# Kernel optimization log

Hardware: AMD Instinct MI355X
Metric: run time of the kernel (lower is better)

The kernel has to match this reference:

```python
"""Hybrid decoder trunk (Hymba-style parallel head groups).

Each layer: RMSNorm -> ONE combined input projection whose columns are split into
  * S5 diagonal state-space head group (32 channel groups x 16 channels, 64-dim complex
    diagonal state per group, ZOH, associative scan, Re(C x)+D u, GELU + GLU)
  * sliding-window (128) grouped-query attention head group (8 query heads, 2 kv heads,
    head dim 64, learned per-head attention sinks, NoPE, banded 128-blocks)
per-branch RMSNorm, concatenation over head groups, ONE output projection, residual add;
then RMSNorm -> SwiGLU FFN -> residual add; then per-layer input embedding p[i]
projected to D_MODEL and gated by sigmoid(RMSNorm(h) W), residual add. Final RMSNorm.

Inputs: x (BATCH, SEQ, D_MODEL), p (DEPTH, BATCH, SEQ, 256), per-layer weights stacked
along a leading DEPTH axis. Output: (BATCH, SEQ, D_MODEL).
"""
import math
import jax
import jax.numpy as jnp
from jax import lax


D_MODEL = 1024
BATCH = 8
SEQ = 4096
DEPTH = 4

SSM_WIDTH = D_MODEL // 2
SSM_GROUP_WIDTH = 16
N_SSM_GROUPS = SSM_WIDTH // SSM_GROUP_WIDTH
SSM_STATE = 64
HEAD_DIM = 64
N_Q_HEADS = (D_MODEL - SSM_WIDTH) // HEAD_DIM
N_KV_HEADS = 2
GQA_GROUP = N_Q_HEADS // N_KV_HEADS
ATTN_WIDTH = N_Q_HEADS * HEAD_DIM
KV_WIDTH = N_KV_HEADS * HEAD_DIM
IN_WIDTH = SSM_WIDTH + ATTN_WIDTH + 2 * KV_WIDTH
MIX_WIDTH = SSM_WIDTH + ATTN_WIDTH
WINDOW = 128
BLOCK = 128
FFN_HIDDEN = int(math.ceil(8 * D_MODEL / 3 / 256) * 256)
PLE_DIM = 256
RMS_EPS = 1e-6
DT_MIN = 1e-3
DT_MAX = 1e-1


def rms_norm(x, g):
    xf = x.astype(jnp.float32)
    y = xf * lax.rsqrt(jnp.mean(xf * xf, axis=-1, keepdims=True) + RMS_EPS)
    return (y * g.astype(jnp.float32)).astype(x.dtype)


def s5_mixer(u, a_re, a_im, log_dt, b_re, b_im, c_re, c_im, d_skip, w_glu):
    """u: (B, L, SSM_WIDTH) -> (B, L, SSM_WIDTH). Causal diagonal complex SSM."""
    bsz, seq, _ = u.shape
    f32 = jnp.float32
    uf = u.astype(f32).reshape(bsz, seq, N_SSM_GROUPS, SSM_GROUP_WIDTH)
    ar = a_re.astype(f32)
    ai = a_im.astype(f32)
    dt = jnp.exp(log_dt.astype(f32))[:, None]
    mag = jnp.exp(ar * dt)
    lb_re = mag * jnp.cos(ai * dt)
    lb_im = mag * jnp.sin(ai * dt)
    den = ar * ar + ai * ai
    nr = lb_re - 1.0
    ni = lb_im
    f_re = (nr * ar + ni * ai) / den
    f_im = (ni * ar - nr * ai) / den
    br = b_re.astype(f32)
    bi = b_im.astype(f32)
    bb_re = f_re[..., None] * br - f_im[..., None] * bi
    bb_im = f_re[..., None] * bi + f_im[..., None] * br
    bu_re = jnp.einsum('blgh,gph->blgp', uf, bb_re)
    bu_im = jnp.einsum('blgh,gph->blgp', uf, bb_im)
    a_t_re = jnp.broadcast_to(lb_re[None, None], (1, seq, N_SSM_GROUPS, SSM_STATE))
    a_t_im = jnp.broadcast_to(lb_im[None, None], (1, seq, N_SSM_GROUPS, SSM_STATE))

    def combine(e1, e2):
        a1r, a1i, b1r, b1i = e1
        a2r, a2i, b2r, b2i = e2
        return (a2r * a1r - a2i * a1i,
                a2r * a1i + a2i * a1r,
                a2r * b1r - a2i * b1i + b2r,
                a2r * b1i + a2i * b1r + b2i)

    _, _, xr, xi = lax.associative_scan(combine, (a_t_re, a_t_im, bu_re, bu_im), axis=1)
    y = (jnp.einsum('blgp,ghp->blgh', xr, c_re.astype(f32))
         - jnp.einsum('blgp,ghp->blgh', xi, c_im.astype(f32)))
    y = y.reshape(bsz, seq, SSM_WIDTH) + d_skip.astype(f32) * uf.reshape(bsz, seq, SSM_WIDTH)
    y = jax.nn.gelu(y)
    y = y * jax.nn.sigmoid(y @ w_glu.astype(f32))
    return y.astype(u.dtype)


def sliding_window_attention(q, k, v, sinks):
    """q: (B, L, Hq, dh); k, v: (B, L, Hkv, dh); sinks: (Hq,). Causal window WINDOW."""
    bsz, seq, _, dh = q.shape
    nb = seq // BLOCK
    qb = q.reshape(bsz, nb, BLOCK, N_KV_HEADS, GQA_GROUP, dh)
    kb = k.reshape(bsz, nb, BLOCK, N_KV_HEADS, dh)
    vb = v.reshape(bsz, nb, BLOCK, N_KV_HEADS, dh)
    pad = ((0, 0), (1, 0), (0, 0), (0, 0), (0, 0))
    k_prev = jnp.pad(kb, pad)[:, :-1]
    v_prev = jnp.pad(vb, pad)[:, :-1]
    keys = jnp.concatenate([k_prev, kb], axis=2)
    vals = jnp.concatenate([v_prev, vb], axis=2)
    scale = 1.0 / math.sqrt(dh)
    scores = jnp.einsum('bnqhgd,bnkhd->bnhgqk', qb, keys).astype(jnp.float32) * scale
    qpos = jnp.arange(BLOCK)[:, None]
    kpos = jnp.arange(2 * BLOCK)[None, :] - BLOCK
    rel = qpos - kpos
    band = (rel >= 0) & (rel < WINDOW)
    blk = jnp.arange(nb)[:, None, None]
    valid = band[None] & ((blk > 0) | (kpos[None] >= 0))
    scores = jnp.where(valid[None, :, None, None], scores, -jnp.inf)
    sink = sinks.astype(jnp.float32).reshape(N_KV_HEADS, GQA_GROUP)[None, None, :, :, None, None]
    sink = jnp.broadcast_to(sink, scores.shape[:-1] + (1,))
    probs = jax.nn.softmax(jnp.concatenate([scores, sink], axis=-1), axis=-1)[..., :-1]
    out = jnp.einsum('bnhgqk,bnkhd->bnqhgd', probs.astype(v.dtype), vals)
    return out.reshape(bsz, seq, N_Q_HEADS * dh)


def swiglu(h, w_in, w_out):
    gu = h @ w_in
    gate, up = jnp.split(gu, 2, axis=-1)
    return (jax.nn.silu(gate) * up) @ w_out


def setup_inputs(seed: int = 0) -> dict:
    key = jax.random.key(seed)
    ks = jax.random.split(key, 26)
    f32 = jnp.float32

    def nrm(k, shape, scale):
        return jax.random.normal(k, shape, f32) * scale

    def gain(k, shape):
        return 1.0 + 0.02 * jax.random.normal(k, shape, f32)

    G, P, H = N_SSM_GROUPS, SSM_STATE, SSM_GROUP_WIDTH
    n_idx = jnp.arange(P, dtype=f32)
    ssm_a_re = -0.5 + 0.01 * jax.random.normal(ks[3], (DEPTH, G, P), f32)
    ssm_a_im = math.pi * n_idx[None, None, :] + 0.01 * jax.random.normal(ks[4], (DEPTH, G, P), f32)
    ssm_log_dt = jax.random.uniform(ks[5], (DEPTH, G), f32,
                                    math.log(DT_MIN), math.log(DT_MAX))
    return {
        "x": nrm(ks[0], (BATCH, SEQ, D_MODEL), 1.0),
        "p": nrm(ks[1], (DEPTH, BATCH, SEQ, PLE_DIM), 1.0),
        "norm_mix": gain(ks[2], (DEPTH, D_MODEL)),
        "w_in": nrm(ks[6], (DEPTH, D_MODEL, IN_WIDTH), D_MODEL ** -0.5),
        "ssm_a_re": ssm_a_re,
        "ssm_a_im": ssm_a_im,
        "ssm_log_dt": ssm_log_dt,
        "ssm_b_re": nrm(ks[7], (DEPTH, G, P, H), (2 * H) ** -0.5),
        "ssm_b_im": nrm(ks[8], (DEPTH, G, P, H), (2 * H) ** -0.5),
        "ssm_c_re": nrm(ks[9], (DEPTH, G, H, P), (2 * P) ** -0.5),
        "ssm_c_im": nrm(ks[10], (DEPTH, G, H, P), (2 * P) ** -0.5),
        "ssm_d": nrm(ks[11], (DEPTH, SSM_WIDTH), 1.0),
        "ssm_w_glu": nrm(ks[12], (DEPTH, SSM_WIDTH, SSM_WIDTH), SSM_WIDTH ** -0.5),
        "attn_sinks": nrm(ks[13], (DEPTH, N_Q_HEADS), 0.5),
        "norm_ssm_out": gain(ks[14], (DEPTH, SSM_WIDTH)),
        "norm_attn_out": gain(ks[15], (DEPTH, ATTN_WIDTH)),
        "w_out": nrm(ks[16], (DEPTH, MIX_WIDTH, D_MODEL), MIX_WIDTH ** -0.5),
        "norm_ffn": gain(ks[17], (DEPTH, D_MODEL)),
        "w_ffn_in": nrm(ks[18], (DEPTH, D_MODEL, 2 * FFN_HIDDEN), D_MODEL ** -0.5),
        "w_ffn_out": nrm(ks[19], (DEPTH, FFN_HIDDEN, D_MODEL), FFN_HIDDEN ** -0.5),
        "norm_ple": gain(ks[20], (DEPTH, D_MODEL)),
        "w_ple_gate": nrm(ks[21], (DEPTH, D_MODEL, D_MODEL), D_MODEL ** -0.5),
        "w_ple_proj": nrm(ks[22], (DEPTH, PLE_DIM, D_MODEL), PLE_DIM ** -0.5),
        "norm_final": gain(ks[23], (D_MODEL,)),
    }


def reference(x, p, norm_mix, w_in, ssm_a_re, ssm_a_im, ssm_log_dt, ssm_b_re, ssm_b_im,
              ssm_c_re, ssm_c_im, ssm_d, ssm_w_glu, attn_sinks, norm_ssm_out, norm_attn_out,
              w_out, norm_ffn, w_ffn_in, w_ffn_out, norm_ple, w_ple_gate, w_ple_proj,
              norm_final):
    bsz, seq, _ = x.shape
    h = x
    splits = [SSM_WIDTH, SSM_WIDTH + ATTN_WIDTH, SSM_WIDTH + ATTN_WIDTH + KV_WIDTH]
    for i in range(DEPTH):
        hn = rms_norm(h, norm_mix[i])
        proj = hn @ w_in[i]
        u, q, k, v = jnp.split(proj, splits, axis=-1)
        ssm_out = s5_mixer(u, ssm_a_re[i], ssm_a_im[i], ssm_log_dt[i], ssm_b_re[i], ssm_b_im[i],
                           ssm_c_re[i], ssm_c_im[i], ssm_d[i], ssm_w_glu[i])
        attn_out = sliding_window_attention(
            q.reshape(bsz, seq, N_Q_HEADS, HEAD_DIM),
            k.reshape(bsz, seq, N_KV_HEADS, HEAD_DIM),
            v.reshape(bsz, seq, N_KV_HEADS, HEAD_DIM),
            attn_sinks[i])
        mixed = jnp.concatenate([rms_norm(ssm_out, norm_ssm_out[i]),
                                 rms_norm(attn_out, norm_attn_out[i])], axis=-1)
        h = h + mixed @ w_out[i]
        h = h + swiglu(rms_norm(h, norm_ffn[i]), w_ffn_in[i], w_ffn_out[i])
        gate = jax.nn.sigmoid(rms_norm(h, norm_ple[i]) @ w_ple_gate[i])
        h = h + gate * (p[i] @ w_ple_proj[i])
    return rms_norm(h, norm_final)
```

## Files before the change

### kernel.hip

```cpp
#include <hip/hip_runtime.h>
#include <hip/hip_cooperative_groups.h>
#include <cstdio>
#include <cstdint>
namespace cg = cooperative_groups;

#ifndef MK_MULTI
#define MK_MULTI 0
#endif

#ifndef PROBE_REP
#define PROBE_REP 0
#endif
#ifndef PH_MASK
#define PH_MASK 0xFFFF
#endif
#define PH_EN(k) (((PH_MASK) >> (k)) & 1)
#define LAS __attribute__((address_space(3)))
#define GAS __attribute__((address_space(1)))
typedef unsigned short bf16_t;
typedef short bf16x8 __attribute__((ext_vector_type(8)));
typedef short bf16x4 __attribute__((ext_vector_type(4)));
typedef float f32x4 __attribute__((ext_vector_type(4)));
typedef float f32x2 __attribute__((ext_vector_type(2)));
typedef unsigned u32x4 __attribute__((ext_vector_type(4)));
typedef unsigned u32x2 __attribute__((ext_vector_type(2)));

constexpr int DM = 1024, BATCH = 8, SEQ = 4096, DEPTH = 4, MTOK = BATCH * SEQ;
constexpr int SSMW = 512, NG = 32, NS = 64, ATTW = 512, KVW = 128, INW = 1280, FFH = 2816, PLE = 256;
constexpr float EPS = 1e-6f;
constexpr float QSCALE = 0.125f * 1.4426950408889634f;
constexpr float LOG2E = 1.4426950408889634f;

constexpr size_t MiB = 1u << 20;
constexpr size_t WS_SSQ = 472 * MiB;
constexpr size_t WS_BMAT = 4 * MiB;
constexpr size_t WS_CMAT = 5 * MiB;
constexpr size_t WS_LAM = 6 * MiB;
constexpr size_t WS_W = 8 * MiB, W_LAYER = 24 * MiB;
constexpr size_t WO_IN = 0, WO_GLU = 2 * MiB + 512 * 1024, WO_OUT = 3 * MiB, WO_FI = 5 * MiB, WO_FO = 16 * MiB, WO_G = 21 * MiB + 512 * 1024, WO_P = 23 * MiB + 512 * 1024;
constexpr size_t WS_HB = 104 * MiB;
constexpr size_t WS_PB = 168 * MiB;
constexpr size_t WS_PP = 232 * MiB;
constexpr size_t WS_OV = 296 * MiB;
constexpr size_t WS_HID = WS_OV;
constexpr size_t WS_UG = WS_OV, WS_Q = WS_OV + 32 * MiB, WS_K = WS_OV + 64 * MiB, WS_V = WS_OV + 72 * MiB, WS_YG = WS_OV + 80 * MiB, WS_MIX = WS_OV + 112 * MiB;
constexpr size_t WS_END = 478 * MiB;
static_assert(WO_P + (size_t)1024 * 256 * 2 <= W_LAYER, "weight map");
static_assert(WS_HID + (size_t)MTOK * FFH * 2 <= WS_SSQ && WS_MIX + (size_t)MTOK * 1024 * 2 <= WS_SSQ, "ws map");

constexpr int LDS_BYTES = 147456;
constexpr int LDS_FAC_OFF = 131072, LDS_BAR_OFF = 147440;
constexpr size_t WS_CTL = 0, CTL_ZERO_BYTES = 16384;
constexpr int NPHASE = 1 + 7 * DEPTH + 1;

__device__ __forceinline__ unsigned cvt_pk_bf16(float lo, float hi) { unsigned r; asm volatile("v_cvt_pk_bf16_f32 %0, %1, %2" : "=v"(r) : "v"(lo), "v"(hi)); return r; }
__device__ __forceinline__ unsigned f2bf(float f) { unsigned u = __builtin_bit_cast(unsigned, f); return (u + 0x7fffu + ((u >> 16) & 1u)) >> 16; }
__device__ __forceinline__ float bflo(unsigned w) { return __builtin_bit_cast(float, w << 16); }
__device__ __forceinline__ float bfhi(unsigned w) { return __builtin_bit_cast(float, w & 0xffff0000u); }
__device__ __forceinline__ float sigm(float x) { return __builtin_amdgcn_rcpf(1.f + __builtin_amdgcn_exp2f(-LOG2E * x)); }
#define LDS_WAIT() asm volatile("s_waitcnt lgkmcnt(0)" ::: "memory")
#ifndef WT_STORES
#define WT_STORES 0
#endif
__device__ __forceinline__ void st16(void* p, u32x4 v) {
#if WT_STORES
    asm volatile("global_store_dwordx4 %0, %1, off sc0 sc1" :: "v"(p), "v"(v) : "memory");
#else
    *(u32x4*)p = v;
#endif
}
#define LBAR() do { asm volatile("s_waitcnt lgkmcnt(0)" ::: "memory"); __builtin_amdgcn_s_barrier(); asm volatile("" ::: "memory"); } while (0)
typedef unsigned long long ssq_t;
__device__ __forceinline__ void ssq_add(ssq_t* p, float v) { atomicAdd(p, (ssq_t)(v * 268435456.f)); }
__device__ __forceinline__ float ssq_get(const ssq_t* p) { return (float)(*p) * (1.f / 268435456.f); }
__device__ __forceinline__ int opaque_tid() { int t = threadIdx.x; asm volatile("" : "+v"(t)); return t; }

namespace pg8 {
constexpr int BM = 256, BK = 64, HALF = 128, HTB = HALF * BK * 2, STAGE_BYTES = 8 * HTB, NXCD = 8, WGM = 4;
__host__ __device__ __forceinline__ int lds_byte(int r, int c) { const int st = (r >> 4) * 2 + (c >> 5), rr = r & 15, cc = c & 31, ob = rr * 64 + cc * 2; return st * 1024 + (ob ^ (((ob >> 9) & 1) << 5)); }
__host__ __device__ __forceinline__ void stage_rc(int b, int& R, int& C) { const int st = b / 1024, sb = b % 1024, swz = sb ^ (((sb >> 9) & 1) << 5); R = (st >> 1) * 16 + swz / 64; C = (st & 1) * 32 + (swz % 64) / 2; }
__host__ __device__ __forceinline__ int perm32(int rho) { const int n = rho >> 4, i = rho & 15; return 8 * (i >> 2) + 4 * n + (i & 3); }

struct Unit { int pm, pn; };
struct Gemm { const bf16_t* A; const bf16_t* Bt; int M, N, K; };

struct StaticOrder {
    int nM, nN, nwg, G, c;
    __host__ __device__ void init(int M, int N, int G_, int c_) { nM = M / BM; nN = N / BM; nwg = nM * nN; G = G_; c = c_; }
    __host__ __device__ bool next(int i, Unit& u) const {
        const long L = (long)i * G + c; if (L >= nwg) return false;
        int wgid = (int)L; { const int q = nwg / NXCD, r = nwg % NXCD, xcd = wgid % NXCD, off = wgid / NXCD; wgid = (xcd < r ? xcd * (q + 1) : r * (q + 1) + (xcd - r) * q) + off; }
        const int nig = WGM * nN, gid = wgid / nig, fm = gid * WGM, gsz = (nM - fm) < WGM ? (nM - fm) : WGM;
        u.pm = fm + ((wgid % nig) % gsz); u.pn = (wgid % nig) / gsz; return true;
    }
};

template <class Epi>
__device__ __forceinline__ void gemm_phase(LAS unsigned char* lds, const Gemm g, const StaticOrder& S, const Epi& E) {
    const int tid = opaque_tid(), wid = __builtin_amdgcn_readfirstlane(tid >> 6), lane = tid & 63, wr = wid >> 2, wc = wid & 3, fr = lane & 15, fq = lane >> 4;
    const int K = g.K, nt = K / BK;
    unsigned voffA, voffB;
    { int R, C; stage_rc(tid * 16, R, C); const int Rb = Epi::PERM ? ((R & ~31) + perm32(R & 31)) : R;
        voffA = (unsigned)(R * K + C) * 2u; voffB = (unsigned)(Rb * K + C) * 2u; }
    const size_t pstep = (size_t)64 * K * 2;
    const size_t kstep = (size_t)(BK * 2);
    const size_t hstep = (size_t)HALF * K * 2;
    const size_t tstep = 2 * hstep;
    const unsigned ldsw = (unsigned)wid * 1024u;
    const int aoff = lds_byte(wr * 64 + fr, fq * 8), boff = lds_byte(wc * 32 + fr, fq * 8);
#define PG8_SA(b, h) (((b) * 2 + (h)) * HTB)
#define PG8_SB(b, h) ((4 + (b) * 2 + (h)) * HTB)
#define PG8_STAGE(bufoff, gbase, voff) do { _Pragma("unroll") for (int _i = 0; _i < 2; ++_i) \
        __builtin_amdgcn_global_load_lds((const unsigned*)((const char*)(gbase) + _i * pstep + (voff)), (LAS unsigned*)(lds + (bufoff) + ldsw + _i * 8192), 16, 0, 0); } while (0)
#define PG8_LDA(dst, b, h) do { _Pragma("unroll") for (int m = 0; m < 4; ++m) _Pragma("unroll") for (int k = 0; k < 2; ++k) dst[m][k] = *(const LAS bf16x8*)(lds + PG8_SA(b, h) + aoff + m * 2048 + k * 1024); } while (0)
#define PG8_LDB(dst, b, h) do { _Pragma("unroll") for (int n = 0; n < 2; ++n) _Pragma("unroll") for (int k = 0; k < 2; ++k) dst[n][k] = *(const LAS bf16x8*)(lds + PG8_SB(b, h) + boff + n * 2048 + k * 1024); } while (0)
#define PG8_MMA(ai, bj, At, Bt) do { __builtin_amdgcn_s_setprio(1); _Pragma("unroll") for (int m = 0; m < 4; ++m) _Pragma("unroll") for (int n = 0; n < 2; ++n) _Pragma("unroll") for (int k = 0; k < 2; ++k) \
        acc[ai][bj][m][n] = __builtin_amdgcn_mfma_f32_16x16x32_bf16(Bt[n][k], At[m][k], acc[ai][bj][m][n], 0, 0, 0); __builtin_amdgcn_s_setprio(0); } while (0)
#define PG8_WAIT_V(n) asm volatile("s_waitcnt vmcnt(" #n ")" ::: "memory")
#define PG8_WAIT_L(n) asm volatile("s_waitcnt lgkmcnt(" #n ")" ::: "memory")
#define PG8_BAR __builtin_amdgcn_s_barrier()
#define PG8_SCHED __builtin_amdgcn_sched_barrier(0)
    Unit cur, nxt; int ui = 0;
    if (!S.next(0, cur)) return;
    f32x4 acc[2][2][4][2];
#pragma unroll
    for (int a = 0; a < 2; ++a)
#pragma unroll
        for (int b = 0; b < 2; ++b)
#pragma unroll
// ... 234 lines not shown
    const int nblk = N / 32, kb = item / nblk, nb = item % nblk, k0 = 64 * kb, n0 = 32 * nb;
    float wv[32];
#pragma unroll
    for (int i = 0; i < 32; ++i) { const int kk = 2 * i + (lane >> 5); wv[i] = W[(size_t)(k0 + kk) * N + n0 + (lane & 31)]; }
    if (s0) {
#pragma unroll
        for (int i = 0; i < 32; ++i) { const int k = k0 + 2 * i + (lane >> 5); const float* sp = (k < ksplit) ? (s0 + k) : (s1 + (k - ksplit)); wv[i] *= *sp; } }
#pragma unroll
    for (int i = 0; i < 32; ++i) { const int kk = 2 * i + (lane >> 5); scr[kk * 33 + (lane & 31)] = wv[i]; }
    LDS_WAIT();
    int nr0 = n0;
    if (ffn_map) { if (n0 < FFH) nr0 = 256 * (n0 / 128) + (n0 % 128); else { const int j = n0 - FFH; nr0 = 256 * (j / 128) + 128 + (j % 128); } }
    const int c = lane & 7;
#pragma unroll
    for (int j = 0; j < 4; ++j) { const int n = (lane >> 3) + 8 * j; const LAS float* s = scr + (8 * c) * 33 + n;
        u32x4 o; o.x = cvt_pk_bf16(s[0 * 33], s[1 * 33]); o.y = cvt_pk_bf16(s[2 * 33], s[3 * 33]); o.z = cvt_pk_bf16(s[4 * 33], s[5 * 33]); o.w = cvt_pk_bf16(s[6 * 33], s[7 * 33]);
        *(u32x4*)(WT + (size_t)(nr0 + n) * K + k0 + 8 * c) = o; }
    LDS_WAIT();
}

__device__ __forceinline__ float wave_sum(float v) {
#pragma unroll
    for (int o = 1; o < 64; o <<= 1) v += __shfl_xor(v, o);
    return v;
}

__device__ __forceinline__ void sincos_acc(float x, float& s, float& c) {
    const float nf = rintf(x * 0.6366197723675814f); const int n = (int)nf;
    float r = __builtin_fmaf(nf, -1.5707962513e+00f, x); r = __builtin_fmaf(nf, -7.5497894159e-08f, r); r = __builtin_fmaf(nf, -5.3903029534e-15f, r);
    const float r2 = r * r;
    float sp = __builtin_fmaf(r2, 2.7557319224e-06f, -1.9841269841e-04f); sp = __builtin_fmaf(sp, r2, 8.3333333333e-03f); sp = __builtin_fmaf(sp, r2, -1.6666666667e-01f); sp = __builtin_fmaf(sp * r2, r, r);
    float cp = __builtin_fmaf(r2, -2.7557319224e-07f, 2.4801587302e-05f); cp = __builtin_fmaf(cp, r2, -1.3888888889e-03f); cp = __builtin_fmaf(cp, r2, 4.1666666667e-02f); cp = __builtin_fmaf(cp, r2, -0.5f); cp = __builtin_fmaf(cp, r2, 1.0f);
    const int q = n & 3;
    const float ss = (q & 1) ? cp : sp, cc = (q & 1) ? sp : cp;
    s = (q & 2) ? -ss : ss; c = ((q + 1) & 2) ? -cc : cc;
}

__device__ __forceinline__ void prologue(const Args& a, LAS unsigned char* lds, unsigned char* ws) {
    const int tid = opaque_tid(), lane = tid & 63, wave = tid >> 6;
    const int G = gridDim.x, gw = blockIdx.x * 8 + wave, NGW = G * 8;
    const int gtid = blockIdx.x * 512 + tid, NT = G * 512;
    LAS float* scr = (LAS float*)(lds + wave * 16384);
    constexpr int IT_IN = 16 * 40, IT_GLU = 8 * 16, IT_OUT = 16 * 32, IT_FI = 16 * 176, IT_FO = 44 * 32, IT_G = 16 * 32, IT_P = 4 * 32;
    constexpr int IT_L = IT_IN + IT_GLU + IT_OUT + IT_FI + IT_FO + IT_G + IT_P;
    for (int it = gw; it < IT_L * DEPTH; it += NGW) {
        const int l = it / IT_L; int r = it % IT_L;
        unsigned char* wl = ws + WS_W + (size_t)l * W_LAYER;
        if (r < IT_IN) { tr_item(a.in[I_WIN] + (size_t)l * DM * INW, DM, INW, (bf16_t*)(wl + WO_IN), a.in[I_NMIX] + l * DM, a.in[I_NMIX] + l * DM, DM, false, scr, r, lane); continue; } r -= IT_IN;
        if (r < IT_GLU) { tr_item(a.in[I_WGLU] + (size_t)l * SSMW * SSMW, SSMW, SSMW, (bf16_t*)(wl + WO_GLU), nullptr, nullptr, 0, false, scr, r, lane); continue; } r -= IT_GLU;
        if (r < IT_OUT) { tr_item(a.in[I_WOUT] + (size_t)l * DM * DM, DM, DM, (bf16_t*)(wl + WO_OUT), a.in[I_NSSM] + l * SSMW, a.in[I_NATT] + l * ATTW, SSMW, false, scr, r, lane); continue; } r -= IT_OUT;
        if (r < IT_FI) { tr_item(a.in[I_WFI] + (size_t)l * DM * 2 * FFH, DM, 2 * FFH, (bf16_t*)(wl + WO_FI), a.in[I_NFFN] + l * DM, a.in[I_NFFN] + l * DM, DM, true, scr, r, lane); continue; } r -= IT_FI;
        if (r < IT_FO) { tr_item(a.in[I_WFO] + (size_t)l * FFH * DM, FFH, DM, (bf16_t*)(wl + WO_FO), nullptr, nullptr, 0, false, scr, r, lane); continue; } r -= IT_FO;
        if (r < IT_G) { tr_item(a.in[I_WG] + (size_t)l * DM * DM, DM, DM, (bf16_t*)(wl + WO_G), a.in[I_NPLE] + l * DM, a.in[I_NPLE] + l * DM, DM, false, scr, r, lane); continue; } r -= IT_G;
        tr_item(a.in[I_WP] + (size_t)l * PLE * DM, PLE, DM, (bf16_t*)(wl + WO_P), nullptr, nullptr, 0, false, scr, r, lane);
    }
    {
        ssq_t* ssq0 = ssq_ptr(ws, 0, 0); bf16_t* HB = (bf16_t*)(ws + WS_HB);
        for (int m = gw; m < MTOK; m += 2 * NGW) {
            const int m2 = m + NGW;
            const bool has2 = m2 < MTOK; const int mm2 = has2 ? m2 : m;
            const f32x4* xr = (const f32x4*)(a.in[I_X] + (size_t)m * DM) + lane; const f32x4* xr2 = (const f32x4*)(a.in[I_X] + (size_t)mm2 * DM) + lane;
            f32x4 v[4], v2[4];
#pragma unroll
            for (int j = 0; j < 4; ++j) { v[j] = xr[64 * j]; v2[j] = xr2[64 * j]; }
            u32x2* hb = (u32x2*)(HB + (size_t)m * DM) + lane; u32x2* hb2 = (u32x2*)(HB + (size_t)mm2 * DM) + lane;
            float s = 0.f, s2 = 0.f;
#pragma unroll
            for (int j = 0; j < 4; ++j) { u32x2 w; w.x = cvt_pk_bf16(v[j][0], v[j][1]); w.y = cvt_pk_bf16(v[j][2], v[j][3]); hb[64 * j] = w; s += (v[j][0] * v[j][0] + v[j][1] * v[j][1]) + (v[j][2] * v[j][2] + v[j][3] * v[j][3]);
                u32x2 w2; w2.x = cvt_pk_bf16(v2[j][0], v2[j][1]); w2.y = cvt_pk_bf16(v2[j][2], v2[j][3]); if (has2) hb2[64 * j] = w2; s2 += (v2[j][0] * v2[j][0] + v2[j][1] * v2[j][1]) + (v2[j][2] * v2[j][2] + v2[j][3] * v2[j][3]); }
            s = wave_sum(s); s2 = wave_sum(s2);
            if (lane == 0) { ssq0[m] = (ssq_t)(s * 268435456.f); if (has2) ssq0[m2] = (ssq_t)(s2 * 268435456.f); }
        }
    }
    {
        const f32x4* p4 = (const f32x4*)a.in[I_P]; u32x4* pb = (u32x4*)(ws + WS_PB);
        const int n8 = DEPTH * MTOK * PLE / 8;
#pragma unroll 4
        for (int i = gtid; i < n8; i += NT) { const f32x4 v0 = p4[2 * i], v1 = p4[2 * i + 1]; u32x4 w; w.x = cvt_pk_bf16(v0[0], v0[1]); w.y = cvt_pk_bf16(v0[2], v0[3]); w.z = cvt_pk_bf16(v1[0], v1[1]); w.w = cvt_pk_bf16(v1[2], v1[3]); pb[i] = w; }
    }
    {
        u32x4* z = (u32x4*)(ws + WS_SSQ); const int n4 = DEPTH * 6 * MTOK / 2;
        for (int i = gtid; i < n4; i += NT) if (i >= MTOK / 2) z[i] = (u32x4){0u, 0u, 0u, 0u};
    }
    if (gtid < DEPTH * NG * NS) {
        const int l = gtid >> 11, g = (gtid >> 6) & 31, p = gtid & 63, lg = l * NG + g;
        const float dt = __expf(a.in[I_LDT][lg]);
        const float ar = a.in[I_ARE][lg * NS + p], ai = a.in[I_AIM][lg * NS + p];
        const float mag = __expf(ar * dt); float sn, cs; sincos_acc(ai * dt, sn, cs);
        const float lr = mag * cs, li = mag * sn;
        const float den = ar * ar + ai * ai, nr = lr - 1.f, ni = li;
        const float fr = (nr * ar + ni * ai) / den, fi = (ni * ar - nr * ai) / den;
        bf16_t* Bm = (bf16_t*)(ws + WS_BMAT) + (size_t)lg * 128 * 16; bf16_t* Cm = (bf16_t*)(ws + WS_CMAT) + (size_t)lg * 16 * 128;
        const float* bre = a.in[I_BRE] + ((size_t)lg * NS + p) * 16; const float* bim = a.in[I_BIM] + ((size_t)lg * NS + p) * 16;
#pragma unroll
        for (int h = 0; h < 16; ++h) { const float br = bre[h], bi = bim[h];
            Bm[p * 16 + h] = (bf16_t)f2bf(fr * br - fi * bi); Bm[(64 + p) * 16 + h] = (bf16_t)f2bf(fr * bi + fi * br);
            Cm[h * 128 + 2 * p] = (bf16_t)f2bf(a.in[I_CRE][((size_t)lg * 16 + h) * NS + p]); Cm[h * 128 + 2 * p + 1] = (bf16_t)f2bf(-a.in[I_CIM][((size_t)lg * 16 + h) * NS + p]); }
        f32x2* lam = (f32x2*)(ws + WS_LAM); lam[lg * NS + p] = (f32x2){lr, li};
    }
}

constexpr int SSM_BU = 0, SSM_BU_STRIDE = 260;
constexpr int SSM_X = 0, SSM_X_STRIDE = 272;
constexpr int SSM_E = 128 * 260 * 4;
constexpr int SSM_U = SSM_E + 8 * 64 * 8;
static_assert(SSM_U + 256 * 32 <= LDS_BAR_OFF && 256 * SSM_X_STRIDE <= SSM_E, "S5 LDS map");
__device__ __forceinline__ void ssm_item(LAS unsigned char* lds, int b, int g, int l, const Args& a, unsigned char* ws) {
    const int tid = opaque_tid(), lane = tid & 63, w = __builtin_amdgcn_readfirstlane(tid >> 6), fr = lane & 15, fq = lane >> 4;
    const int lg = l * NG + g;
    const bf16_t* UGg = (const bf16_t*)(ws + WS_UG) + ((size_t)g * MTOK + (size_t)b * SEQ) * 16;
    const bf16_t* Bm = (const bf16_t*)(ws + WS_BMAT) + (size_t)lg * 128 * 16; const bf16_t* Cm = (const bf16_t*)(ws + WS_CMAT) + (size_t)lg * 16 * 128;
    bf16_t* YG = (bf16_t*)(ws + WS_YG) + (size_t)b * SEQ * 512 + g * 16;
    LAS float* BuS = (LAS float*)(lds + SSM_BU); LAS f32x2* Es = (LAS f32x2*)(lds + SSM_E); LAS unsigned char* XS = lds + SSM_X; LAS unsigned char* US = lds + SSM_U;
    const int p = lane, t0 = 32 * w;
    const bf16x8 zero8 = {0, 0, 0, 0, 0, 0, 0, 0};
    bf16x8 bB[8];
#pragma unroll
    for (int j = 0; j < 8; ++j) { const bf16x8 t = *(const bf16x8*)(Bm + (j * 16 + fr) * 16 + 8 * (fq & 1)); bB[j] = (fq < 2) ? t : zero8; asm volatile("" : "+v"(bB[j])); }
    bf16x8 cB[4];
#pragma unroll
    for (int ks = 0; ks < 4; ++ks) { cB[ks] = *(const bf16x8*)(Cm + fr * 128 + ks * 32 + 8 * fq); asm volatile("" : "+v"(cB[ks])); }
    const float dsk = a.in[I_D][l * SSMW + g * 16 + fr];
    const f32x2 lam = ((const f32x2*)(ws + WS_LAM))[lg * NS + p];
    const float lr = lam.x, li = lam.y;
    const f32x2 lrr = {lr, lr}, lii = {-li, li};
    float l32r = lr, l32i = li;
#pragma unroll
    for (int j = 0; j < 5; ++j) { const float nr = l32r * l32r - l32i * l32i, ni = 2.f * l32r * l32i; l32r = nr; l32i = ni; }
    float xpr = 0.f, xpi = 0.f;
    bf16x8 a_next[2];
#pragma unroll
    for (int i = 0; i < 2; ++i) { const bf16x8 t = *(const bf16x8*)(UGg + (size_t)(t0 + 16 * i + fr) * 16 + 8 * (fq & 1)); a_next[i] = (fq < 2) ? t : zero8; }
#pragma unroll 1
    for (int c = 0; c < SEQ / 256; ++c) {
        bf16x8 a_cur[2] = {a_next[0], a_next[1]};
        { const int cn = (c + 1 < SEQ / 256) ? c + 1 : c;
#pragma unroll
            for (int i = 0; i < 2; ++i) { const bf16x8 t = *(const bf16x8*)(UGg + (size_t)(cn * 256 + t0 + 16 * i + fr) * 16 + 8 * (fq & 1)); a_next[i] = (fq < 2) ? t : zero8; }
        }
#pragma unroll
        for (int i = 0; i < 2; ++i) {
            if (fq < 2) *(LAS bf16x8*)(US + (t0 + 16 * i + fr) * 32 + fq * 16) = a_cur[i];
#pragma unroll
            for (int j = 0; j < 8; ++j) {
                const f32x4 d = __builtin_amdgcn_mfma_f32_16x16x32_bf16(a_cur[i], bB[j], (f32x4){0.f, 0.f, 0.f, 0.f}, 0, 0, 0);
                *(LAS f32x4*)(BuS + (j * 16 + fr) * SSM_BU_STRIDE + t0 + 16 * i + 4 * fq) = d;
            }
        }
        LBAR();
        f32x2 xl[32]; { f32x2 x = {0.f, 0.f};
#pragma unroll
            for (int j4 = 0; j4 < 8; ++j4) { const f32x4 br4 = *(const LAS f32x4*)(BuS + p * SSM_BU_STRIDE + t0 + 4 * j4), bi4 = *(const LAS f32x4*)(BuS + (64 + p) * SSM_BU_STRIDE + t0 + 4 * j4);
#pragma unroll
                for (int r = 0; r < 4; ++r) { const int j = 4 * j4 + r; const f32x2 bb = {br4[r], bi4[r]}; const f32x2 xs = {x.y, x.x};
                    x = lrr * x + (lii * xs + bb); xl[j] = x; } }
            Es[w * 64 + p] = x; }
        LBAR();
        { float cr = xpr, ci = xpi, mr = 0.f, mi = 0.f;
#pragma unroll
            for (int j = 0; j < 8; ++j) { if (j == w) { mr = cr; mi = ci; } const f32x2 e = Es[j * 64 + p];
                const float nr = l32r * cr - l32i * ci + e.x, ni = l32r * ci + l32i * cr + e.y; cr = nr; ci = ni; }
            xpr = cr; xpi = ci;
            f32x2 mm = {mr, mi};
#pragma unroll
            for (int j = 0; j < 32; ++j) { const f32x2 ms = {mm.y, mm.x}; mm = lrr * mm + lii * ms;
                const f32x2 X = xl[j] + mm;
                *(LAS unsigned*)(XS + (t0 + j) * SSM_X_STRIDE + p * 4) = cvt_pk_bf16(X.x, X.y); } }
        LBAR();
#pragma unroll
        for (int i = 0; i < 2; ++i) {
            f32x4 y = (f32x4){0.f, 0.f, 0.f, 0.f};
#pragma unroll
            for (int ks = 0; ks < 4; ++ks) { const bf16x8 xa = *(const LAS bf16x8*)(XS + (t0 + 16 * i + fr) * SSM_X_STRIDE + ks * 64 + fq * 16);
                y = __builtin_amdgcn_mfma_f32_16x16x32_bf16(xa, cB[ks], y, 0, 0, 0); }
#pragma unroll
            for (int r = 0; r < 4; ++r) { const int tl = t0 + 16 * i + 4 * fq + r;
                const float uu = bflo((unsigned)*(const LAS bf16_t*)(US + tl * 32 + fr * 2));
                const float v = y[r] + dsk * uu;
                const float o = v * sigm(1.5957691216f * (v + 0.044715f * v * v * v));
                YG[(size_t)(c * 256 + tl) * 512 + fr] = (bf16_t)(cvt_pk_bf16(o, 0.f) & 0xffffu); }
        }
        LBAR();
    }
    __syncthreads();
}

constexpr int ATT_KS = 0, ATT_K_STRIDE = 272;
constexpr int ATT_VT = 256 * 272, ATT_V_STRIDE = 528;
static_assert(ATT_VT + 128 * ATT_V_STRIDE <= LDS_BYTES, "attention LDS");
__device__ __forceinline__ void attn_item(LAS unsigned char* lds, int b, int nb, int l, const Args& a, unsigned char* ws, int ssq_type = 2) {
    const int tid = opaque_tid(), lane = tid & 63, w = __builtin_amdgcn_readfirstlane(tid >> 6), fr = lane & 15, fq = lane >> 4;
    const bf16_t* Qg = (const bf16_t*)(ws + WS_Q); const bf16_t* Kg = (const bf16_t*)(ws + WS_K); const bf16_t* Vg = (const bf16_t*)(ws + WS_V);
    bf16_t* MIX = (bf16_t*)(ws + WS_MIX); ssq_t* ssq_att = ssq_ptr(ws, l, ssq_type);
    const int row0 = b * SEQ + nb * 128;
    const int krow0 = row0 - 128;
#pragma unroll
    for (int i = 0; i < 8; ++i) { const int pi = tid + i * 512, r = pi >> 4, cp = pi & 15;
        const bool ok = (nb > 0 || r >= 128);
        u32x4 v = *(const u32x4*)(Kg + (size_t)(ok ? krow0 + r : row0) * 128 + cp * 8);
        if (!ok) v = (u32x4){0u, 0u, 0u, 0u};
        *(LAS u32x4*)(lds + ATT_KS + r * ATT_K_STRIDE + cp * 16) = v; }
#pragma unroll
    for (int i = 0; i < 8; ++i) { const int pi = tid + i * 512, r = pi & 255, cp = pi >> 8;
        const bool ok = (nb > 0 || r >= 128);
        u32x4 v = *(const u32x4*)(Vg + (size_t)(ok ? krow0 + r : row0) * 128 + cp * 8);
        if (!ok) v = (u32x4){0u, 0u, 0u, 0u};
        LAS unsigned char* vb = lds + ATT_VT + (cp * 8) * ATT_V_STRIDE + r * 2;
        *(LAS bf16_t*)(vb + 0 * ATT_V_STRIDE) = (bf16_t)(v.x & 0xffffu); *(LAS bf16_t*)(vb + 1 * ATT_V_STRIDE) = (bf16_t)(v.x >> 16);
        *(LAS bf16_t*)(vb + 2 * ATT_V_STRIDE) = (bf16_t)(v.y & 0xffffu); *(LAS bf16_t*)(vb + 3 * ATT_V_STRIDE) = (bf16_t)(v.y >> 16);
        *(LAS bf16_t*)(vb + 4 * ATT_V_STRIDE) = (bf16_t)(v.z & 0xffffu); *(LAS bf16_t*)(vb + 5 * ATT_V_STRIDE) = (bf16_t)(v.z >> 16);
        *(LAS bf16_t*)(vb + 6 * ATT_V_STRIDE) = (bf16_t)(v.w & 0xffffu); *(LAS bf16_t*)(vb + 7 * ATT_V_STRIDE) = (bf16_t)(v.w >> 16); }
    __syncthreads();
    const int h = w, kvh = w >> 2;
    const float sink2 = a.in[I_SINK][l * 8 + h] * LOG2E;
    const float NEG = -__builtin_inff();
    bf16x8 qn0 = *(const bf16x8*)(Qg + (size_t)(row0 + fr) * 512 + h * 64 + 8 * fq), qn1 = *(const bf16x8*)(Qg + (size_t)(row0 + fr) * 512 + h * 64 + 32 + 8 * fq);
    for (int qt = 0; qt < 8; ++qt) {
        const bf16x8 q0 = qn0, q1 = qn1;
        if (qt < 7) { qn0 = *(const bf16x8*)(Qg + (size_t)(row0 + (qt + 1) * 16 + fr) * 512 + h * 64 + 8 * fq); qn1 = *(const bf16x8*)(Qg + (size_t)(row0 + (qt + 1) * 16 + fr) * 512 + h * 64 + 32 + 8 * fq); }
        f32x4 s[9];
#pragma unroll
        for (int i = 0; i < 9; ++i) {
            const LAS unsigned char* kp = lds + ATT_KS + (16 * (qt + i) + fr) * ATT_K_STRIDE + kvh * 128 + fq * 16;
            const bf16x8 k0 = *(const LAS bf16x8*)kp, k1 = *(const LAS bf16x8*)(kp + 64);
            f32x4 d = __builtin_amdgcn_mfma_f32_16x16x32_bf16(k0, q0, (f32x4){0.f, 0.f, 0.f, 0.f}, 0, 0, 0);
            s[i] = __builtin_amdgcn_mfma_f32_16x16x32_bf16(k1, q1, d, 0, 0, 0);
        }
#pragma unroll
        for (int r = 0; r < 4; ++r) { if (!(4 * fq + r > fr)) s[0][r] = NEG; if (!(4 * fq + r <= fr)) s[8][r] = NEG; }
        if (nb == 0) {
#pragma unroll
            for (int i = 0; i < 8; ++i) if (i < 8 - qt) s[i] = (f32x4){NEG, NEG, NEG, NEG};
        }
        float mx = sink2;
#pragma unroll
        for (int i = 0; i < 9; ++i) mx = fmaxf(mx, fmaxf(fmaxf(s[i][0], s[i][1]), fmaxf(s[i][2], s[i][3])));
        mx = fmaxf(mx, __shfl_xor(mx, 16)); mx = fmaxf(mx, __shfl_xor(mx, 32));
        float sum = 0.f;
#pragma unroll
        for (int i = 0; i < 9; ++i)
#pragma unroll
            for (int r = 0; r < 4; ++r) { const float e = __builtin_amdgcn_exp2f(s[i][r] - mx); s[i][r] = e; sum += e; }
        sum += __shfl_xor(sum, 16); sum += __shfl_xor(sum, 32);
        sum += __builtin_amdgcn_exp2f(sink2 - mx);
        const float inv = __builtin_amdgcn_rcpf(sum);
        f32x4 o[4];
#pragma unroll
        for (int dt = 0; dt < 4; ++dt) o[dt] = (f32x4){0.f, 0.f, 0.f, 0.f};
#pragma unroll
        for (int i = 0; i < 8; i += 2) {
            u32x4 pw; pw.x = cvt_pk_bf16(s[i][0], s[i][1]); pw.y = cvt_pk_bf16(s[i][2], s[i][3]); pw.z = cvt_pk_bf16(s[i + 1][0], s[i + 1][1]); pw.w = cvt_pk_bf16(s[i + 1][2], s[i + 1][3]);
            const bf16x8 pb = __builtin_bit_cast(bf16x8, pw);
#pragma unroll
            for (int dt = 0; dt < 4; ++dt) {
                const LAS unsigned char* vp = lds + ATT_VT + (kvh * 64 + dt * 16 + fr) * ATT_V_STRIDE + (16 * (qt + i) + 4 * fq) * 2;
                const u32x2 va = *(const LAS u32x2*)vp, vb = *(const LAS u32x2*)(vp + 32);
                u32x4 vw; vw.x = va.x; vw.y = va.y; vw.z = vb.x; vw.w = vb.y;
                o[dt] = __builtin_amdgcn_mfma_f32_16x16x32_bf16(__builtin_bit_cast(bf16x8, vw), pb, o[dt], 0, 0, 0);
            }
        }
        {
            u32x2 pw; pw.x = cvt_pk_bf16(s[8][0], s[8][1]); pw.y = cvt_pk_bf16(s[8][2], s[8][3]);
            const bf16x4 pb = __builtin_bit_cast(bf16x4, pw);
// ... 216 lines not shown
```

Baseline: 3.916 ms.

## Recast S5 scan as chunked block-Toeplitz matmuls with precomputed per-layer kernels

Replaces the per-timestep MFMA B-projection plus two-level complex scan with a chunked formulation. A prologue precomputes per-group bf16 matrices: an intra-chunk causal Toeplitz kernel (C·Λ^τ·B plus D on the diagonal), a state-to-output readout, and a chunk-end state input map. The SSM item then does mostly MFMA matmuls over 16-step chunks, with one wave running a short sequential inter-chunk state recurrence. This trades serial scan latency and LDS traffic for extra matmul FLOPs and 32 MiB of new workspace. It also adds bf16 rounding of the Toeplitz kernel and a prologue pass over weights.

```diff
diff --git a/kernel.hip b/kernel.hip
--- a/kernel.hip
+++ b/kernel.hip
@@ -44,7 +44,8 @@
 constexpr size_t WS_OV = 296 * MiB;
 constexpr size_t WS_HID = WS_OV;
 constexpr size_t WS_UG = WS_OV, WS_Q = WS_OV + 32 * MiB, WS_K = WS_OV + 64 * MiB, WS_V = WS_OV + 72 * MiB, WS_YG = WS_OV + 80 * MiB, WS_MIX = WS_OV + 112 * MiB;
-constexpr size_t WS_END = 478 * MiB;
+constexpr size_t WS_SSMW = 478 * MiB;
+constexpr size_t WS_END = 510 * MiB;
 static_assert(WO_P + (size_t)1024 * 256 * 2 <= W_LAYER, "weight map");
 static_assert(WS_HID + (size_t)MTOK * FFH * 2 <= WS_SSQ && WS_MIX + (size_t)MTOK * 1024 * 2 <= WS_SSQ, "ws map");
 
@@ -445,103 +446,152 @@
         u32x4* z = (u32x4*)(ws + WS_SSQ); const int n4 = DEPTH * 6 * MTOK / 2;
         for (int i = gtid; i < n4; i += NT) if (i >= MTOK / 2) z[i] = (u32x4){0u, 0u, 0u, 0u};
     }
-    if (gtid < DEPTH * NG * NS) {
-        const int l = gtid >> 11, g = (gtid >> 6) & 31, p = gtid & 63, lg = l * NG + g;
-        const float dt = __expf(a.in[I_LDT][lg]);
-        const float ar = a.in[I_ARE][lg * NS + p], ai = a.in[I_AIM][lg * NS + p];
-        const float mag = __expf(ar * dt); float sn, cs; sincos_acc(ai * dt, sn, cs);
-        const float lr = mag * cs, li = mag * sn;
-        const float den = ar * ar + ai * ai, nr = lr - 1.f, ni = li;
-        const float fr = (nr * ar + ni * ai) / den, fi = (ni * ar - nr * ai) / den;
-        bf16_t* Bm = (bf16_t*)(ws + WS_BMAT) + (size_t)lg * 128 * 16; bf16_t* Cm = (bf16_t*)(ws + WS_CMAT) + (size_t)lg * 16 * 128;
-        const float* bre = a.in[I_BRE] + ((size_t)lg * NS + p) * 16; const float* bim = a.in[I_BIM] + ((size_t)lg * NS + p) * 16;
-#pragma unroll
-        for (int h = 0; h < 16; ++h) { const float br = bre[h], bi = bim[h];
-            Bm[p * 16 + h] = (bf16_t)f2bf(fr * br - fi * bi); Bm[(64 + p) * 16 + h] = (bf16_t)f2bf(fr * bi + fi * br);
-            Cm[h * 128 + 2 * p] = (bf16_t)f2bf(a.in[I_CRE][((size_t)lg * 16 + h) * NS + p]); Cm[h * 128 + 2 * p + 1] = (bf16_t)f2bf(-a.in[I_CIM][((size_t)lg * 16 + h) * NS + p]); }
-        f32x2* lam = (f32x2*)(ws + WS_LAM); lam[lg * NS + p] = (f32x2){lr, li};
-    }
-}
-
-constexpr int SSM_BU = 0, SSM_BU_STRIDE = 260;
-constexpr int SSM_X = 0, SSM_X_STRIDE = 272;
-constexpr int SSM_E = 128 * 260 * 4;
-constexpr int SSM_U = SSM_E + 8 * 64 * 8;
-static_assert(SSM_U + 256 * 32 <= LDS_BAR_OFF && 256 * SSM_X_STRIDE <= SSM_E, "S5 LDS map");
+    {
+        __syncthreads();
+        LAS f32x2* LP = (LAS f32x2*)(lds); LAS f32x2* BB = (LAS f32x2*)(lds + 8704); LAS f32x2* CC = (LAS f32x2*)(lds + 16896); LAS float* KT = (LAS float*)(lds + 25088);
+        for (int item = blockIdx.x; item < 2 * DEPTH * NG; item += G) {
+            const int lg = item >> 1, part = item & 1, l = lg >> 5;
+            if (tid < 64) { const int p = tid;
+                const float dt = __expf(a.in[I_LDT][lg]);
+                const float ar = a.in[I_ARE][lg * NS + p], ai = a.in[I_AIM][lg * NS + p];
+                const float mag = __expf(ar * dt); float sn, cs; sincos_acc(ai * dt, sn, cs);
+                const float lr = mag * cs, li = mag * sn;
+                const float den = ar * ar + ai * ai, nr = lr - 1.f, ni = li;
+                const float fr = (nr * ar + ni * ai) / den, fi = (ni * ar - nr * ai) / den;
+                float pr = 1.f, pi = 0.f;
+                for (int k = 0; k <= 16; ++k) { LP[k * 64 + p] = (f32x2){pr, pi}; const float tr = pr * lr - pi * li, ti = pr * li + pi * lr; pr = tr; pi = ti; }
+                const float* bre = a.in[I_BRE] + ((size_t)lg * NS + p) * 16; const float* bim = a.in[I_BIM] + ((size_t)lg * NS + p) * 16;
+#pragma unroll
+                for (int h = 0; h < 16; ++h) { const float br = bre[h], bi = bim[h]; BB[p * 16 + h] = (f32x2){fr * br - fi * bi, fr * bi + fi * br}; }
+            }
+            for (int i = tid; i < 1024; i += 512) CC[i] = (f32x2){a.in[I_CRE][(size_t)lg * 1024 + i], a.in[I_CIM][(size_t)lg * 1024 + i]};
+            __syncthreads();
+            bf16_t* Mg = (bf16_t*)(ws + WS_SSMW) + (size_t)lg * 131072;
+            if (part == 0) {
+                for (int i = 0; i < 8; ++i) { const int idx = tid + 512 * i, tau = idx >> 8, h = (idx >> 4) & 15, hp = idx & 15; float acc = 0.f;
+                    for (int p = 0; p < 64; ++p) { const f32x2 L = LP[tau * 64 + p], Bp = BB[p * 16 + hp], C = CC[h * 64 + p];
+                        const float Pr = L.x * Bp.x - L.y * Bp.y, Pi = L.x * Bp.y + L.y * Bp.x; acc += C.x * Pr - C.y * Pi; }
+                    if (tau == 0 && h == hp) acc += a.in[I_D][l * SSMW + (lg & 31) * 16 + h];
+                    KT[idx] = acc; }
+                __syncthreads();
+                for (int i = 0; i < 16; ++i) { const int q = tid + 512 * i, row = q >> 5, trow = row >> 4, h = row & 15, cp = q & 31, sc = cp >> 1, hp0 = (cp & 1) * 8;
+                    float v[8];
+#pragma unroll
+                    for (int j = 0; j < 8; ++j) v[j] = (sc <= trow) ? KT[((trow - sc) << 8) + (h << 4) + hp0 + j] : 0.f;
+                    u32x4 w; w.x = cvt_pk_bf16(v[0], v[1]); w.y = cvt_pk_bf16(v[2], v[3]); w.z = cvt_pk_bf16(v[4], v[5]); w.w = cvt_pk_bf16(v[6], v[7]);
+                    *(u32x4*)(Mg + (size_t)row * 256 + cp * 8) = w; }
+            } else {
+                if (tid < 64) ((f32x2*)(ws + WS_LAM))[lg * NS + tid] = LP[16 * 64 + tid];
+                for (int i = 0; i < 8; ++i) { const int q = tid + 512 * i, row = q >> 4, trow = row >> 4, h = row & 15, p0 = (q & 15) * 4;
+                    unsigned wv[4];
+#pragma unroll
+                    for (int j = 0; j < 4; ++j) { const f32x2 L = LP[(trow + 1) * 64 + p0 + j], C = CC[h * 64 + p0 + j]; wv[j] = cvt_pk_bf16(C.x * L.x - C.y * L.y, -(C.x * L.y + C.y * L.x)); }
+                    *(u32x4*)(Mg + 65536 + (size_t)row * 128 + p0 * 2) = (u32x4){wv[0], wv[1], wv[2], wv[3]}; }
+                for (int i = 0; i < 8; ++i) { const int q = tid + 512 * i, n = q >> 5, cp = q & 31, sc = cp >> 1, hp0 = (cp & 1) * 8, p = n >> 1, im = n & 1;
+                    const f32x2 L = LP[(15 - sc) * 64 + p]; float v[8];
+#pragma unroll
+                    for (int j = 0; j < 8; ++j) { const f32x2 Bp = BB[p * 16 + hp0 + j]; v[j] = im ? (L.x * Bp.y + L.y * Bp.x) : (L.x * Bp.x - L.y * Bp.y); }
+                    u32x4 w; w.x = cvt_pk_bf16(v[0], v[1]); w.y = cvt_pk_bf16(v[2], v[3]); w.z = cvt_pk_bf16(v[4], v[5]); w.w = cvt_pk_bf16(v[6], v[7]);
+                    *(u32x4*)(Mg + 98304 + (size_t)n * 256 + cp * 8) = w; }
+            }
+            __syncthreads();
+        }
+    }
+}
+
+constexpr int SS_STRIDE = 528;
+constexpr int SS_UL = 0, SS_SL = 128 * SS_STRIDE;
+static_assert(2 * 128 * SS_STRIDE <= LDS_BAR_OFF, "S5 LDS map");
 __device__ __forceinline__ void ssm_item(LAS unsigned char* lds, int b, int g, int l, const Args& a, unsigned char* ws) {
     const int tid = opaque_tid(), lane = tid & 63, w = __builtin_amdgcn_readfirstlane(tid >> 6), fr = lane & 15, fq = lane >> 4;
     const int lg = l * NG + g;
-    const bf16_t* UGg = (const bf16_t*)(ws + WS_UG) + ((size_t)g * MTOK + (size_t)b * SEQ) * 16;
-    const bf16_t* Bm = (const bf16_t*)(ws + WS_BMAT) + (size_t)lg * 128 * 16; const bf16_t* Cm = (const bf16_t*)(ws + WS_CMAT) + (size_t)lg * 16 * 128;
+    const bf16_t* U = (const bf16_t*)(ws + WS_UG) + ((size_t)g * MTOK + (size_t)b * SEQ) * 16;
+    const bf16_t* Mg = (const bf16_t*)(ws + WS_SSMW) + (size_t)lg * 131072; const bf16_t* Rg = Mg + 65536; const bf16_t* W16 = Mg + 98304;
     bf16_t* YG = (bf16_t*)(ws + WS_YG) + (size_t)b * SEQ * 512 + g * 16;
-    LAS float* BuS = (LAS float*)(lds + SSM_BU); LAS f32x2* Es = (LAS f32x2*)(lds + SSM_E); LAS unsigned char* XS = lds + SSM_X; LAS unsigned char* US = lds + SSM_U;
-    const int p = lane, t0 = 32 * w;
-    const bf16x8 zero8 = {0, 0, 0, 0, 0, 0, 0, 0};
-    bf16x8 bB[8];
-#pragma unroll
-    for (int j = 0; j < 8; ++j) { const bf16x8 t = *(const bf16x8*)(Bm + (j * 16 + fr) * 16 + 8 * (fq & 1)); bB[j] = (fq < 2) ? t : zero8; asm volatile("" : "+v"(bB[j])); }
-    bf16x8 cB[4];
-#pragma unroll
-    for (int ks = 0; ks < 4; ++ks) { cB[ks] = *(const bf16x8*)(Cm + fr * 128 + ks * 32 + 8 * fq); asm volatile("" : "+v"(cB[ks])); }
-    const float dsk = a.in[I_D][l * SSMW + g * 16 + fr];
-    const f32x2 lam = ((const f32x2*)(ws + WS_LAM))[lg * NS + p];
-    const float lr = lam.x, li = lam.y;
-    const f32x2 lrr = {lr, lr}, lii = {-li, li};
-    float l32r = lr, l32i = li;
-#pragma unroll
-    for (int j = 0; j < 5; ++j) { const float nr = l32r * l32r - l32i * l32i, ni = 2.f * l32r * l32i; l32r = nr; l32i = ni; }
-    float xpr = 0.f, xpi = 0.f;
-    bf16x8 a_next[2];
-#pragma unroll
-    for (int i = 0; i < 2; ++i) { const bf16x8 t = *(const bf16x8*)(UGg + (size_t)(t0 + 16 * i + fr) * 16 + 8 * (fq & 1)); a_next[i] = (fq < 2) ? t : zero8; }
+    const int nt0 = w, nt1 = 15 - w;
+    const f32x2 L16 = ((const f32x2*)(ws + WS_LAM))[lg * NS + lane];
+    const f32x2 lrr = {L16.x, L16.x}, lii = {-L16.y, L16.y};
+    f32x2 x = {0.f, 0.f};
+    bf16x8 bfr[8], rfr[4][2];
+#pragma unroll
+    for (int ks = 0; ks < 8; ++ks) bfr[ks] = *(const bf16x8*)(W16 + (size_t)(16 * w + fr) * 256 + ks * 32 + 8 * fq);
+#pragma unroll
+    for (int ks = 0; ks < 4; ++ks) { rfr[ks][0] = *(const bf16x8*)(Rg + (size_t)(16 * nt0 + fr) * 128 + ks * 32 + 8 * fq); rfr[ks][1] = *(const bf16x8*)(Rg + (size_t)(16 * nt1 + fr) * 128 + ks * 32 + 8 * fq); }
 #pragma unroll 1
-    for (int c = 0; c < SEQ / 256; ++c) {
-        bf16x8 a_cur[2] = {a_next[0], a_next[1]};
-        { const int cn = (c + 1 < SEQ / 256) ? c + 1 : c;
-#pragma unroll
-            for (int i = 0; i < 2; ++i) { const bf16x8 t = *(const bf16x8*)(UGg + (size_t)(cn * 256 + t0 + 16 * i + fr) * 16 + 8 * (fq & 1)); a_next[i] = (fq < 2) ? t : zero8; }
-        }
-#pragma unroll
-        for (int i = 0; i < 2; ++i) {
-            if (fq < 2) *(LAS bf16x8*)(US + (t0 + 16 * i + fr) * 32 + fq * 16) = a_cur[i];
-#pragma unroll
-            for (int j = 0; j < 8; ++j) {
-                const f32x4 d = __builtin_amdgcn_mfma_f32_16x16x32_bf16(a_cur[i], bB[j], (f32x4){0.f, 0.f, 0.f, 0.f}, 0, 0, 0);
-                *(LAS f32x4*)(BuS + (j * 16 + fr) * SSM_BU_STRIDE + t0 + 16 * i + 4 * fq) = d;
-            }
-        }
+    for (int hf = 0; hf < 2; ++hf) {
+        const int cb = 128 * hf;
+#pragma unroll
+        for (int i = 0; i < 8; ++i) { const int pi = tid + 512 * i, row = pi >> 5, cp = pi & 31;
+            const u32x4 v = *(const u32x4*)(U + (size_t)(cb + row) * 256 + cp * 8);
+            *(LAS u32x4*)(lds + SS_UL + row * SS_STRIDE + cp * 16) = v; }
         LBAR();
-        f32x2 xl[32]; { f32x2 x = {0.f, 0.f};
-#pragma unroll
-            for (int j4 = 0; j4 < 8; ++j4) { const f32x4 br4 = *(const LAS f32x4*)(BuS + p * SSM_BU_STRIDE + t0 + 4 * j4), bi4 = *(const LAS f32x4*)(BuS + (64 + p) * SSM_BU_STRIDE + t0 + 4 * j4);
-#pragma unroll
-                for (int r = 0; r < 4; ++r) { const int j = 4 * j4 + r; const f32x2 bb = {br4[r], bi4[r]}; const f32x2 xs = {x.y, x.x};
-                    x = lrr * x + (lii * xs + bb); xl[j] = x; } }
-            Es[w * 64 + p] = x; }
+        {
+#pragma unroll
+            for (int m = 0; m < 8; ++m) {
+                f32x4 acc = (f32x4){0.f, 0.f, 0.f, 0.f};
+#pragma unroll
+                for (int ks = 0; ks < 8; ++ks) { const bf16x8 af = *(const LAS bf16x8*)(lds + SS_UL + (16 * m + fr) * SS_STRIDE + ks * 64 + fq * 16);
+                    acc = __builtin_amdgcn_mfma_f32_16x16x32_bf16(af, bfr[ks], acc, 0, 0, 0); }
+#pragma unroll
+                for (int r = 0; r < 4; ++r) *(LAS float*)(lds + SS_SL + (16 * m + 4 * fq + r) * SS_STRIDE + (16 * w + fr) * 4) = acc[r];
+            }
+        }
         LBAR();
-        { float cr = xpr, ci = xpi, mr = 0.f, mi = 0.f;
-#pragma unroll
-            for (int j = 0; j < 8; ++j) { if (j == w) { mr = cr; mi = ci; } const f32x2 e = Es[j * 64 + p];
-                const float nr = l32r * cr - l32i * ci + e.x, ni = l32r * ci + l32i * cr + e.y; cr = nr; ci = ni; }
-            xpr = cr; xpi = ci;
-            f32x2 mm = {mr, mi};
-#pragma unroll
-            for (int j = 0; j < 32; ++j) { const f32x2 ms = {mm.y, mm.x}; mm = lrr * mm + lii * ms;
-                const f32x2 X = xl[j] + mm;
-                *(LAS unsigned*)(XS + (t0 + j) * SSM_X_STRIDE + p * 4) = cvt_pk_bf16(X.x, X.y); } }
+        if (w == 0) {
+            LAS unsigned char* srow = lds + SS_SL + lane * 8; LAS unsigned char* xrow = lds + SS_SL + lane * 4;
+            f32x2 sv[8], svn[8];
+#pragma unroll
+            for (int j = 0; j < 8; ++j) sv[j] = *(const LAS f32x2*)(srow + j * SS_STRIDE);
+#pragma unroll 1
+            for (int c = 0; c < 128; c += 8) {
+                const int cn = (c + 8 < 128) ? c + 8 : c;
+#pragma unroll
+                for (int j = 0; j < 8; ++j) svn[j] = *(const LAS f32x2*)(srow + (cn + j) * SS_STRIDE);
+                asm volatile("" ::: "memory");
+#pragma unroll
+                for (int j = 0; j < 8; ++j) {
+                    *(LAS unsigned*)(xrow + (c + j) * SS_STRIDE) = cvt_pk_bf16(x.x, x.y);
+                    const f32x2 xs = {x.y, x.x};
+                    x = lrr * x + (lii * xs + sv[j]);
+                }
+                asm volatile("" ::: "memory");
+#pragma unroll
+                for (int j = 0; j < 8; ++j) sv[j] = svn[j];
+            }
+        }
         LBAR();
-#pragma unroll
-        for (int i = 0; i < 2; ++i) {
-            f32x4 y = (f32x4){0.f, 0.f, 0.f, 0.f};
-#pragma unroll
-            for (int ks = 0; ks < 4; ++ks) { const bf16x8 xa = *(const LAS bf16x8*)(XS + (t0 + 16 * i + fr) * SSM_X_STRIDE + ks * 64 + fq * 16);
-                y = __builtin_amdgcn_mfma_f32_16x16x32_bf16(xa, cB[ks], y, 0, 0, 0); }
-#pragma unroll
-            for (int r = 0; r < 4; ++r) { const int tl = t0 + 16 * i + 4 * fq + r;
-                const float uu = bflo((unsigned)*(const LAS bf16_t*)(US + tl * 32 + fr * 2));
-                const float v = y[r] + dsk * uu;
-                const float o = v * sigm(1.5957691216f * (v + 0.044715f * v * v * v));
-                YG[(size_t)(c * 256 + tl) * 512 + fr] = (bf16_t)(cvt_pk_bf16(o, 0.f) & 0xffffu); }
+        {
+            f32x4 acc[8][2];
+#pragma unroll
+            for (int m = 0; m < 8; ++m) { acc[m][0] = (f32x4){0.f, 0.f, 0.f, 0.f}; acc[m][1] = (f32x4){0.f, 0.f, 0.f, 0.f}; }
+#pragma unroll
+            for (int ks = 0; ks < 4; ++ks) {
+                const bf16x8 b0 = rfr[ks][0], b1 = rfr[ks][1];
+#pragma unroll
+                for (int m = 0; m < 8; ++m) { const bf16x8 af = *(const LAS bf16x8*)(lds + SS_SL + (16 * m + fr) * SS_STRIDE + ks * 64 + fq * 16);
+                    acc[m][0] = __builtin_amdgcn_mfma_f32_16x16x32_bf16(af, b0, acc[m][0], 0, 0, 0); acc[m][1] = __builtin_amdgcn_mfma_f32_16x16x32_bf16(af, b1, acc[m][1], 0, 0, 0); }
+            }
+#pragma unroll
+            for (int ks = 0; ks < 8; ++ks) {
+                if (2 * ks <= nt1) {
+                    const bool use0 = (2 * ks <= nt0);
+                    const bf16x8 b1 = *(const bf16x8*)(Mg + (size_t)(16 * nt1 + fr) * 256 + ks * 32 + 8 * fq);
+                    const bf16x8 b0 = *(const bf16x8*)(Mg + (size_t)(16 * nt0 + fr) * 256 + ks * 32 + 8 * fq);
+#pragma unroll
+                    for (int m = 0; m < 8; ++m) { const bf16x8 af = *(const LAS bf16x8*)(lds + SS_UL + (16 * m + fr) * SS_STRIDE + ks * 64 + fq * 16);
+                        acc[m][1] = __builtin_amdgcn_mfma_f32_16x16x32_bf16(af, b1, acc[m][1], 0, 0, 0);
+                        if (use0) acc[m][0] = __builtin_amdgcn_mfma_f32_16x16x32_bf16(af, b0, acc[m][0], 0, 0, 0); }
+                }
+            }
+#pragma unroll
+            for (int m = 0; m < 8; ++m)
+#pragma unroll
+                for (int j = 0; j < 2; ++j)
+#pragma unroll
+                    for (int r = 0; r < 4; ++r) { const int c = cb + 16 * m + 4 * fq + r, t = j ? nt1 : nt0;
+                        const float v = acc[m][j][r];
+                        const float o = v * sigm(1.5957691216f * (v + 0.044715f * v * v * v));
+                        YG[(size_t)(16 * c + t) * 512 + fr] = (bf16_t)(cvt_pk_bf16(o, 0.f) & 0xffffu); }
         }
         LBAR();
     }
```

Result: no change. 3.843 ms (-1.9%).
